# Performance work log

Hardware: AMD Instinct MI355X
Metric: run time of the kernel (lower is better)

The kernel has to match this reference:

```python
import math
import numpy as np
import jax, jax.numpy as jnp
from jax import lax

D_MODEL = 1024
BATCH = 16
SEQ = 256
DEPTH = 2
DEC_BATCH = 2
DEC_SEQ = 1024
PAST_LEN = 512

GRID_W = 64
Q_BLOCK = 128
EPS = 1e-6
ROPE_BASE = 10000.0

MLA_HEADS = 8
MLA_Q_RANK = 256
MLA_KV_RANK = 128
MLA_NOPE = 64
MLA_ROPE = 32
MLA_V = 64
MLA_QK = MLA_NOPE + MLA_ROPE
RET_HEADS = 4
RET_DK = 64
RET_DV = 128
RET_CHUNK = 64
DIFF_HEADS = 4
DIFF_DH = 64
DIFF_W = DIFF_HEADS * 2 * DIFF_DH
RWKV_HEADS = 8
RWKV_HS = 64
RWKV_W = RWKV_HEADS * RWKV_HS
RWKV_W_LORA = 64
RWKV_A_LORA = 64
RWKV_G_LORA = 128
D_FF = 2816

EVEN_SIZES = (MLA_Q_RANK, MLA_KV_RANK, MLA_ROPE, RET_HEADS * RET_DK, RET_HEADS * RET_DK, RET_HEADS * RET_DV, RET_HEADS * RET_DV)
EVEN_IN = sum(EVEN_SIZES)
RWKV_SIZES = (RWKV_W, RWKV_W, RWKV_W, RWKV_W_LORA, RWKV_W_LORA, RWKV_A_LORA, RWKV_A_LORA, RWKV_G_LORA)
RWKV_IN = sum(RWKV_SIZES)
ODD_SIZES = (DIFF_W, DIFF_W, DIFF_W, RWKV_IN)
ODD_IN = sum(ODD_SIZES)


def rms_norm(x, g):
    xf = x.astype(jnp.float32)
    y = xf * lax.rsqrt(jnp.mean(jnp.square(xf), axis=-1, keepdims=True) + EPS)
    return (y * g.astype(jnp.float32)).astype(x.dtype)


def split_cols(x, sizes):
    idx = np.cumsum(sizes)[:-1].tolist()
    return jnp.split(x, idx, axis=-1)


def modulation(cond, ada_w, ada_b):
    m = (jax.nn.silu(cond) @ ada_w + ada_b)[:, None, :]
    return jnp.split(m, 6, axis=-1)


def axial_rope(row, col, rot_dim):
    n_freq = rot_dim // 4
    inv = ROPE_BASE ** (-jnp.arange(n_freq, dtype=jnp.float32) / n_freq)
    ang = jnp.concatenate([row.astype(jnp.float32)[:, None] * inv, col.astype(jnp.float32)[:, None] * inv], -1)
    return jnp.cos(ang), jnp.sin(ang)


def apply_rope(x, cos, sin):
    shape = (x.shape[1],) + (1,) * (x.ndim - 3) + (cos.shape[-1],)
    cos, sin = cos.reshape(shape), sin.reshape(shape)
    xf = x.astype(jnp.float32)
    x1, x2 = xf[..., 0::2], xf[..., 1::2]
    out = jnp.stack([x1 * cos - x2 * sin, x1 * sin + x2 * cos], -1).reshape(x.shape)
    return out.astype(x.dtype)


def rope_tail(x, cos, sin):
    r = 2 * cos.shape[-1]
    return jnp.concatenate([x[..., :-r], apply_rope(x[..., -r:], cos, sin)], -1)


def centred_neighbours(x):
    xp = jnp.pad(x, ((0, 0), (1, 1), (0, 0)))
    return 0.5 * (xp[:, :-2] + xp[:, 2:])


def dwconv3(x, w, b):
    xp = jnp.pad(x, ((0, 0), (1, 1), (0, 0)))
    return xp[:, :-2] * w[0] + x * w[1] + xp[:, 2:] * w[2] + b


def attend_blocks(q, k, v):
    b, nq, h, dq = q.shape
    nb = nq // Q_BLOCK
    scale = dq ** -0.5
    qb = jnp.moveaxis(q.reshape(b, nb, Q_BLOCK, h, dq), 1, 0)

    def one_block(qi):
        s = jnp.einsum('bqhd,bkhd->bhqk', qi, k).astype(jnp.float32) * scale
        p = jax.nn.softmax(s, axis=-1).astype(v.dtype)
        return jnp.einsum('bhqk,bkhe->bqhe', p, v)

    o = lax.map(one_block, qb)
    return jnp.moveaxis(o, 0, 1).reshape(b, nq, h, v.shape[-1])


def diff_attend_blocks(q, k, v, lam):
    b, nq, h, _, d = q.shape
    nb = nq // Q_BLOCK
    scale = d ** -0.5
    qb = jnp.moveaxis(q.reshape(b, nb, Q_BLOCK, h, 2, d), 1, 0)

    def one_block(qi):
        s = jnp.einsum('bqhcd,bkhcd->bchqk', qi, k).astype(jnp.float32) * scale
        p = jax.nn.softmax(s, axis=-1)
        w = (p[:, 0] - lam * p[:, 1]).astype(v.dtype)
        return jnp.einsum('bhqk,bkhe->bqhe', w, v)

    o = lax.map(one_block, qb)
    return jnp.moveaxis(o, 0, 1).reshape(b, nq, h, v.shape[-1])


def retention_chunks(q, k, v, log_g, s0):
    b, n, h, _ = q.shape
    dv = v.shape[-1]
    nc = n // RET_CHUNK

    def chunks(t):
        return jnp.moveaxis(t.astype(jnp.float32).reshape(b, nc, RET_CHUNK, h, t.shape[-1]), 1, 0)

    pos = jnp.arange(RET_CHUNK, dtype=jnp.float32)
    diff = pos[:, None] - pos[None, :]
    intra = jnp.where(diff >= 0, jnp.exp(log_g[:, None, None] * jnp.maximum(diff, 0.0)), 0.0)
    q_dec = jnp.exp(log_g[None, :] * (pos[:, None] + 1.0))
    k_dec = jnp.exp(log_g[None, :] * (RET_CHUNK - 1.0 - pos[:, None]))
    c_dec = jnp.exp(log_g * RET_CHUNK)

    def step(state, inp):
        qc, kc, vc = inp
        scores = jnp.einsum('bihd,bjhd->bhij', qc, kc) * intra
        o = jnp.einsum('bhij,bjhe->bihe', scores, vc) + jnp.einsum('bihd,bhde->bihe', qc * q_dec[:, :, None], state)
        state = state * c_dec[:, None, None] + jnp.einsum('bjhd,bjhe->bhde', kc * k_dec[:, :, None], vc)
        return state, o

    state, o = lax.scan(step, s0.astype(jnp.float32), (chunks(q), chunks(k), chunks(v)))
    return jnp.moveaxis(o, 0, 1).reshape(b, n, h, dv), state


def retention_bidir(q, k, v, decay_logit, s0f, s0b):
    log_g = -jax.nn.softplus(-decay_logit.astype(jnp.float32))
    o_f, s_f = retention_chunks(q, k, v, log_g[0], s0f)
    o_b, s_b = retention_chunks(q[:, ::-1], k[:, ::-1], v[:, ::-1], log_g[1], s0b)
    return o_f + o_b[:, ::-1], s_f, s_b


def rwkv7_scan(r, decay, k, v, kk, a, s0):
    def step(state, inp):
        r_t, w_t, k_t, v_t, kk_t, a_t = inp
        sa = jnp.einsum('bhvk,bhk->bhv', state, kk_t)
        state = (state * w_t[:, :, None, :] - sa[..., None] * (kk_t * a_t)[:, :, None, :]
                 + v_t[..., None] * k_t[:, :, None, :])
        return state, jnp.einsum('bhvk,bhk->bhv', state, r_t)

    xs = tuple(jnp.moveaxis(t, 1, 0) for t in (r, decay, k, v, kk, a))
    state, y = lax.scan(step, s0.astype(jnp.float32), xs)
    return jnp.moveaxis(y, 0, 1), state


def rwkv_inputs(p, mu, w0, w_up, a0, a_up, g_up, k_k, k_a):
    b, n, _ = p.shape
    p = p + (centred_neighbours(p) - p) * mu
    r, k, v, wdf, wdb, adf, adb, gd = split_cols(p, RWKV_SIZES)
    hs = (b, n, RWKV_HEADS, RWKV_HS)
    r, k, v = (t.astype(jnp.float32).reshape(hs) for t in (r, k, v))
    kk = k * k_k.reshape(RWKV_HEADS, RWKV_HS)
    kk = kk * lax.rsqrt(jnp.sum(kk * kk, axis=-1, keepdims=True) + EPS)
    g = jax.nn.sigmoid(gd) @ g_up
    dirs = []
    for d, (wd, ad) in enumerate(((wdf, adf), (wdb, adb))):
        pre = (w0[d] + jnp.tanh(wd) @ w_up[d]).astype(jnp.float32)
        decay = jnp.exp(-jnp.exp(-jax.nn.softplus(-pre) - 0.5)).reshape(hs)
        a = jax.nn.sigmoid((a0[d] + ad @ a_up[d]).astype(jnp.float32)).reshape(hs)
        k_d = k * (1.0 + (a - 1.0) * k_a.reshape(RWKV_HEADS, RWKV_HS))
        dirs.append((decay, a, k_d))
    return r, v, kk, g, dirs


def rwkv_mix(rw, s0f, s0b, r_k, gn):
    r, v, kk, g, dirs = rw
    (w_f, a_f, k_f), (w_b, a_b, k_b) = dirs
    b, n = r.shape[:2]
    y_f, s_f = rwkv7_scan(r, w_f, k_f, v, kk, a_f, s0f)
    y_b, s_b = rwkv7_scan(r[:, ::-1], w_b[:, ::-1], k_b[:, ::-1], v[:, ::-1], kk[:, ::-1], a_b[:, ::-1], s0b)
    y = rms_norm(y_f + y_b[:, ::-1], gn.reshape(RWKV_HEADS, RWKV_HS))
    bonus = (jnp.sum(r * k_f * r_k, -1, keepdims=True) + jnp.sum(r * k_b * r_k, -1, keepdims=True)) * v
    return (y + bonus).reshape(b, n, RWKV_W) * g, s_f, s_b


def mla_keys_values(ckv, krope, w_ukv, kn):
    b, n, _ = ckv.shape
    kv = (ckv @ w_ukv).reshape(b, n, MLA_HEADS, MLA_NOPE + MLA_V)
    k_nope, v = kv[..., :MLA_NOPE], kv[..., MLA_NOPE:]
    k_rope = jnp.broadcast_to(krope[:, :, None, :], (b, n, MLA_HEADS, MLA_ROPE))
    return rms_norm(jnp.concatenate([k_nope, k_rope], -1), kn), v


def even_inputs(h, pe):
    w_in, q_norm, kv_norm, w_uq, w_ukv, qn, kn = pe[:7]
    b, n, _ = h.shape
    cq, ckv, krope, rq, rk, rv, rg = split_cols(h @ w_in, EVEN_SIZES)
    q = rms_norm((rms_norm(cq, q_norm) @ w_uq).reshape(b, n, MLA_HEADS, MLA_QK), qn)
    ckv = rms_norm(ckv, kv_norm)
    k, v = mla_keys_values(ckv, krope, w_ukv, kn)
    rq = rq.reshape(b, n, RET_HEADS, RET_DK)
    rk = rk.reshape(b, n, RET_HEADS, RET_DK) * (RET_DK ** -0.5)
    rv = rv.reshape(b, n, RET_HEADS, RET_DV)
    return q, k, v, ckv, krope, rq, rk, rv, rg


def even_output(mla_o, ret_o, rg, ret_gn, dtype):
    b, n = mla_o.shape[:2]
    ret = jax.nn.silu(rg) * rms_norm(ret_o, ret_gn.reshape(RET_HEADS, RET_DV)).reshape(b, n, -1)
    return jnp.concatenate([mla_o.reshape(b, n, -1).astype(dtype), ret.astype(dtype)], -1)


def even_context(h, pe):
    q, k, v, ckv, krope, rq, rk, rv, rg = even_inputs(h, pe)
    mla_o = attend_blocks(q, k, v)
    s0 = jnp.zeros((h.shape[0], RET_HEADS, RET_DK, RET_DV), jnp.float32)
    ret_o, s_f, s_b = retention_bidir(rq, rk, rv, pe[7], s0, s0)
    out = even_output(mla_o, ret_o, rg, pe[8], h.dtype)
    return out, ckv, krope, jnp.stack([s_f, s_b], 1).astype(h.dtype)


def even_latent(h, ckv_c, krope_c, st, pe, cos, sin):
    q, k, v, _, _, rq, rk, rv, rg = even_inputs(h, pe)
    q, k = rope_tail(q, cos, sin), rope_tail(k, cos, sin)
    k_c, v_c = mla_keys_values(ckv_c, krope_c, pe[4], pe[6])
    mla_o = attend_blocks(q, jnp.concatenate([k, k_c], 1), jnp.concatenate([v, v_c], 1))
    ret_o, _, _ = retention_bidir(rq, rk, rv, pe[7], st[:, 0], st[:, 1])
    return even_output(mla_o, ret_o, rg, pe[8], h.dtype)


def odd_inputs(h, po):
    w_in, qn, kn = po[:3]
    b, n, _ = h.shape
    dq, dk, dv, p = split_cols(h @ w_in, ODD_SIZES)
    q = rms_norm(dq.reshape(b, n, DIFF_HEADS, 2, DIFF_DH), qn)
    k = rms_norm(dk.reshape(b, n, DIFF_HEADS, 2, DIFF_DH), kn)
    v = dv.reshape(b, n, DIFF_HEADS, 2 * DIFF_DH)
    rw = rwkv_inputs(p, *po[5:13])
# ... rest of the reference not shown
```

## Files before the change

kernel.hip:

```cpp
#include <hip/hip_runtime.h>
#include <cstdio>
#include <cstdint>

#define LAS __attribute__((address_space(3)))
typedef unsigned short bf16_t;
typedef short bf16x8 __attribute__((ext_vector_type(8)));
typedef short bf16x4 __attribute__((ext_vector_type(4)));
typedef float f32x4 __attribute__((ext_vector_type(4)));
typedef float f32x2 __attribute__((ext_vector_type(2)));
typedef unsigned u32x2 __attribute__((ext_vector_type(2)));
typedef unsigned u32x4 __attribute__((ext_vector_type(4)));

#define REP_MASK 0u
#define ATT_REP 0
#define SCAN_REP 0
#ifndef CHUNKED_SCAN
#define CHUNKED_SCAN 1
#endif
#ifndef ONE_LAUNCH
#define ONE_LAUNCH 1
#endif

constexpr int NTHREADS = 512;
constexpr int LDS_BYTES = 144 * 1024;
// ... 303 lines not shown
#define PG8_BAR __builtin_amdgcn_s_barrier()
#define PG8_SCHED __builtin_amdgcn_sched_barrier(0)
#define PG8_UA(u) ((const char*)g.A + (size_t)(u).pm * 2 * hstepA + (size_t)(u).ks * g.Ksp * 2)
#define PG8_UB(u) ((const char*)g.Bt + (size_t)(u).pn * 2 * hstepB + (size_t)(u).ks * g.Ksp * 2)
    BUnit cur, nxt; int ui = 0;
    if (!big_next(g, 0, F.G, F.bid, cur)) return;
    f32x4 acc[2][2][4][2];
#pragma unroll
    for (int a = 0; a < 2; ++a)
#pragma unroll
        for (int b = 0; b < 2; ++b)
#pragma unroll
            for (int m = 0; m < 4; ++m)
#pragma unroll
                for (int n = 0; n < 2; ++n) acc[a][b][m][n] = (f32x4){0.f, 0.f, 0.f, 0.f};
    bf16x8 At[4][2], B0[2][2], B1[2][2];
    const char* cA = PG8_UA(cur); const char* cB = PG8_UB(cur);
    PG8_STAGE(PG8_SB(0, 0), cB, voffB); PG8_STAGE(PG8_SB(0, 1), cB + hstepB, voffB); PG8_STAGE(PG8_SA(0, 0), cA, voffA); PG8_STAGE(PG8_SA(0, 1), cA + hstepA, voffA);
    if (wr == 1) PG8_BAR;
    PG8_WAIT_V(2); PG8_BAR;
    PG8_STAGE(PG8_SB(1, 0), cB + kstep, voffB); PG8_STAGE(PG8_SA(1, 0), cA + kstep, voffA); PG8_STAGE(PG8_SB(1, 1), cB + hstepB + kstep, voffB);
    PG8_WAIT_V(6); PG8_BAR;
    for (;;) {
        const bool has_next = big_next(g, ui + 1, F.G, F.bid, nxt);
        const char* nA = has_next ? PG8_UA(nxt) : cA; const char* nB = has_next ? PG8_UB(nxt) : cB;
        for (int t = 0; t < nt; t += 2) {
            const bool last = (t == nt - 2);
            const char* a1 = cA + (size_t)(t + 1) * kstep;
            const char* a2 = last ? nA : cA + (size_t)(t + 2) * kstep; const char* b2 = last ? nB : cB + (size_t)(t + 2) * kstep;
            const char* a3 = a2 + kstep; const char* b3 = b2 + kstep;
            PG8_LDB(B0, 0, 0); PG8_LDB(B1, 0, 1); PG8_SCHED; PG8_LDA(At, 0, 0); PG8_STAGE(PG8_SA(1, 1), a1 + hstepA, voffA);
            PG8_WAIT_V(8); PG8_WAIT_L(0); PG8_BAR; PG8_MMA(0, 0, At, B0); PG8_MMA(0, 1, At, B1); PG8_BAR; PG8_SCHED;
            PG8_LDA(At, 0, 1); PG8_STAGE(PG8_SB(0, 0), b2, voffB); PG8_STAGE(PG8_SB(0, 1), b2 + hstepB, voffB); PG8_STAGE(PG8_SA(0, 0), a2, voffA);
            PG8_WAIT_V(8); PG8_WAIT_L(0); PG8_BAR; PG8_MMA(1, 0, At, B0); PG8_MMA(1, 1, At, B1); PG8_BAR; PG8_SCHED;
            PG8_LDB(B0, 1, 0); PG8_LDB(B1, 1, 1); PG8_SCHED; PG8_LDA(At, 1, 0); PG8_STAGE(PG8_SA(0, 1), a2 + hstepA, voffA);
            PG8_WAIT_V(8); PG8_WAIT_L(0); PG8_BAR; PG8_MMA(0, 0, At, B0); PG8_MMA(0, 1, At, B1); PG8_BAR; PG8_SCHED;
            PG8_LDA(At, 1, 1); PG8_STAGE(PG8_SB(1, 0), b3, voffB); PG8_STAGE(PG8_SB(1, 1), b3 + hstepB, voffB); PG8_STAGE(PG8_SA(1, 0), a3, voffA);
            PG8_WAIT_V(8); PG8_WAIT_L(0); PG8_BAR; PG8_MMA(1, 0, At, B0); PG8_MMA(1, 1, At, B1); PG8_BAR; PG8_SCHED;
        }
        if (wr == 0) PG8_BAR;
        {
            const int row0 = cur.pm * 256 + wr * 64 + fr, col0 = cur.pn * 256 + wc * 32 + (PERM ? 8 : 4) * fq;
#pragma unroll
            for (int ai = 0; ai < 2; ++ai)
#pragma unroll
                for (int m = 0; m < 4; ++m)
#pragma unroll
                    for (int bj = 0; bj < 2; ++bj) {
                        if constexpr (PERM) E.e8(row0 + ai * 128 + m * 16, col0 + bj * 128, acc[ai][bj][m][0], acc[ai][bj][m][1], cur.ks);
                        else {
#pragma unroll
                            for (int n = 0; n < 2; ++n) E(row0 + ai * 128 + m * 16, col0 + bj * 128 + n * 16, acc[ai][bj][m][n], cur.ks);
                        }
                    }
        }
        if (!has_next) break;
#pragma unroll
        for (int a = 0; a < 2; ++a)
#pragma unroll
            for (int b = 0; b < 2; ++b)
#pragma unroll
                for (int m = 0; m < 4; ++m)
#pragma unroll
                    for (int n = 0; n < 2; ++n) acc[a][b][m][n] = (f32x4){0.f, 0.f, 0.f, 0.f};
        cur = nxt; cA = nA; cB = nB; ++ui;
        if (wr == 1) PG8_BAR;
    }
    PG8_WAIT_V(0);
    PG8_BAR;
#undef PG8_SA
#undef PG8_SB
#undef PG8_STAGE
#undef PG8_LDA
#undef PG8_LDB
#undef PG8_MMA
#undef PG8_WAIT_V
#undef PG8_WAIT_L
#undef PG8_BAR
#undef PG8_SCHED
#undef PG8_UA
#undef PG8_UB
}

struct CvtJob { const float* src; bf16_t* dst; int K, N, Npad, tiles; };
__device__ __forceinline__ void cvt_tile(const Frame& F, const CvtJob& j, int t) {
    LAS float* tile = (LAS float*)F.lds;
    const int tk = j.K / 64, kt = t % tk, ntile = t / tk, k0 = kt * 64, n0 = ntile * 64;
    const int tid = F.tid;
    {
        const int r = tid >> 4, c4 = (tid & 15) * 4;
#pragma unroll
        for (int i = 0; i < 2; ++i) {
            const int kr = r + 32 * i;
            f32x4 v = (f32x4){0.f, 0.f, 0.f, 0.f};
            if (n0 + c4 < j.N) v = *(const f32x4*)(j.src + (size_t)(k0 + kr) * j.N + n0 + c4);
            tile[kr * 65 + c4 + 0] = v[0]; tile[kr * 65 + c4 + 1] = v[1]; tile[kr * 65 + c4 + 2] = v[2]; tile[kr * 65 + c4 + 3] = v[3];
        }
    }
    __syncthreads();
    {
        const int n = tid >> 3, kq = (tid & 7) * 8;
        u32x4 w;
        w.x = pack2(tile[(kq + 0) * 65 + n], tile[(kq + 1) * 65 + n]); w.y = pack2(tile[(kq + 2) * 65 + n], tile[(kq + 3) * 65 + n]);
        w.z = pack2(tile[(kq + 4) * 65 + n], tile[(kq + 5) * 65 + n]); w.w = pack2(tile[(kq + 6) * 65 + n], tile[(kq + 7) * 65 + n]);
        *(u32x4*)(j.dst + (size_t)(n0 + n) * j.K + k0 + kq) = w;
    }
    __syncthreads();
}

__device__ __forceinline__ void cvt_group(const Frame& F, const PRef& p, int group, int bfirst, int nb, int rot0) {
    if (F.bid < bfirst || F.bid >= bfirst + nb) return;
    unsigned char* ws = p.ws();
    const int vb = F.bid - bfirst;
    int rot = rot0;
#define CVT(srcp, dstoff, K_, N_, Npad_) do { CvtJob jb; jb.src = (srcp); jb.dst = (bf16_t*)(ws + (dstoff)); jb.K = (K_); jb.N = (N_); jb.Npad = (Npad_); jb.tiles = ((K_) / 64) * ((Npad_) / 64); \
        for (int t = (vb + nb - (rot % nb)) % nb; t < jb.tiles; t += nb) cvt_tile(F, jb, t); rot += jb.tiles; } while (0)
    if (group == 0) {
        CVT(p.in(19), WS_WAIN, 1024, 1952, 2048);
        CVT(p.in(22), WS_WUQ, 256, 768, 768);
        CVT(p.in(23), WS_WUKV, 128, 1024, 1024);
    } else if (group == 1) {
        CVT(p.in(14), WS_WOUT, 1024, 1024, 1024);
        CVT(p.in(15), WS_WUP, 1024, 5632, 5632);
    } else if (group == 3) {
        CVT(p.in(18), WS_WDN, 2816, 1024, 1024);
    } else {
        CVT(p.in(28), WS_WBIN, 1024, 3456, 3584);
        CVT(p.in(14) + (size_t)1024 * 1024, WS_WOUT + (size_t)1024 * 1024 * 2, 1024, 1024, 1024);
        CVT(p.in(15) + (size_t)1024 * 5632, WS_WUP + (size_t)5632 * 1024 * 2, 1024, 5632, 5632);
        CVT(p.in(18) + (size_t)2816 * 1024, WS_WDN + (size_t)1024 * 2816 * 2, 2816, 1024, 1024);
        CVT(p.in(35), WS_WWUP, 64, 512, 512);
        CVT(p.in(35) + 64 * 512, WS_WWUP + 512 * 64 * 2, 64, 512, 512);
        CVT(p.in(37), WS_WAUP, 64, 512, 512);
        CVT(p.in(37) + 64 * 512, WS_WAUP + 512 * 64 * 2, 64, 512, 512);
        CVT(p.in(38), WS_WGUP, 128, 512, 512);
    }
#undef CVT
}
__device__ __forceinline__ void phase_prep(const Frame& F, const PRef& p) {
    unsigned char* ws = p.ws();
    {
        LAS float* sc = (LAS float*)F.lds;
        LAS float* red = sc + 3 * 1024;
        for (int i = F.tid; i < 3 * 1024; i += NTHREADS) {
            const int c = i >> 10, k = i & 1023;
            const float v = c == 0 ? p.in(9)[k] : p.in(8)[(c - 1) * 1024 + k];
            sc[i] = siluf_(v);
        }
        __syncthreads();
        float* mod = (float*)(ws + WS_MOD);
        FOR_UNITS(u, 192, 0) {
            const int l = u / 96, n0 = (u % 96) * 64, col = F.tid & 63, kg = F.tid >> 6;
            const float* w = p.in(10) + (size_t)l * 1024 * 6144 + (size_t)(kg * 128) * 6144 + n0 + col;
            float a0 = 0.f, a1 = 0.f, a2 = 0.f;
#pragma unroll 8
            for (int k = 0; k < 128; ++k) { const float wv = w[(size_t)k * 6144]; const int kk = kg * 128 + k; a0 += sc[kk] * wv; a1 += sc[1024 + kk] * wv; a2 += sc[2048 + kk] * wv; }
            red[(kg * 3 + 0) * 64 + col] = a0; red[(kg * 3 + 1) * 64 + col] = a1; red[(kg * 3 + 2) * 64 + col] = a2;
            __syncthreads();
            if (F.tid < 192) {
                const int c = F.tid >> 6, cc = F.tid & 63; float s = 0.f;
#pragma unroll
                for (int q = 0; q < 8; ++q) s += red[(q * 3 + c) * 64 + cc];
                mod[(size_t)(l * 3 + c) * 6144 + n0 + cc] = s + p.in(11)[l * 6144 + n0 + cc];
            }
            __syncthreads();
        }
    }
    cvt_group(F, p, 0, 0, F.G, 192);
}

__device__ __forceinline__ void phase_norm(const Frame& F, const float* xa, const float* xb, const bf16_t* part, const float* gate, float* xout,
                                           const float* g, const float* sc, const float* sh, bf16_t* hb, bool do_norm) {
    const int nw = F.G * 8;
    for (int row = F.bid * 8 + F.wave; row < NTOK; row += nw) {
        const float* x = row < NCTX ? xa + (size_t)row * 1024 : xb + (size_t)(row - NCTX) * 1024;
        const int c = cond_of(row);
        f32x4 v[4]; float ss = 0.f;
#pragma unroll
        for (int i = 0; i < 4; ++i) {
            const int col = i * 256 + F.lane * 4;
            v[i] = *(const f32x4*)(x + col);
            if (part) {
                const u32x2 q0 = *(const u32x2*)(part + (size_t)row * 1024 + col), q1 = *(const u32x2*)(part + (size_t)NTOK * 1024 + (size_t)row * 1024 + col);
                const f32x4 ps = (f32x4){bf2f(q0.x & 0xffffu) + bf2f(q1.x & 0xffffu), bf2f(q0.x >> 16) + bf2f(q1.x >> 16), bf2f(q0.y & 0xffffu) + bf2f(q1.y & 0xffffu), bf2f(q0.y >> 16) + bf2f(q1.y >> 16)};
                const f32x4 gt = *(const f32x4*)(gate + c * 6144 + col);
                v[i] = v[i] + gt * ps;
                *(f32x4*)(xout + (size_t)row * 1024 + col) = v[i];
            }
            ss += v[i][0] * v[i][0] + v[i][1] * v[i][1] + v[i][2] * v[i][2] + v[i][3] * v[i][3];
        }
        if (!do_norm) continue;
        ss = wave_sum(ss);
        const float rstd = rsqrtf(ss * (1.0f / 1024.0f) + EPS);
#pragma unroll
        for (int i = 0; i < 4; ++i) {
            const int col = i * 256 + F.lane * 4;
            const f32x4 gg = *(const f32x4*)(g + col), s1 = *(const f32x4*)(sc + c * 6144 + col), s0 = *(const f32x4*)(sh + c * 6144 + col);
            f32x4 h;
// ... 1033 lines not shown

constexpr int NPHASE = 26;
#ifndef PH_ONLY
#define PH_ONLY -1
#endif
#if ONE_LAUNCH
#define SEAM() xcd_barrier(bar)
#else
#define SEAM() do {} while (0)
#endif
#define IN(k) (lo <= (k) && (k) < hi && (PH_ONLY < 0 || (k) == PH_ONLY))
#define END(k) do { if (IN((k) + 1)) SEAM(); } while (0)
#ifndef REP_MASK
#define REP_MASK 0u
#endif
#define REPS(k) for (int rep_ = 0; rep_ < 1 + (int)(((unsigned)REP_MASK >> (k)) & 1u); ++rep_, __syncthreads())

constexpr size_t WS_PARTA = WS_BIG;
constexpr size_t WS_PARTD = WS_U;
static_assert(WS_PARTD + (size_t)2 * NTOK * 1024 * 4 <= WS_ACT, "down-projection slabs overlap ACT");
template <int l>
__device__ __forceinline__ void layer_phases(const Frame& F, const PRef& p, const int lo, const int hi, const XcdBarrier bar) {
    constexpr int pb = 1 + l * 12;
    if (IN(pb + 0)) { REPS(pb + 0) {
        unsigned char* ws = p.ws(); const float* ml = (const float*)(ws + WS_MOD) + (size_t)l * 3 * 6144;
        if (l == 0) phase_norm(F, p.in(0), p.in(1), nullptr, nullptr, nullptr, p.in(12), ml + 1024, ml + 0, (bf16_t*)(ws + WS_HB), true);
        else { float* xbuf = p.out(); phase_norm(F, xbuf, xbuf + (size_t)NCTX * 1024, (const bf16_t*)(ws + WS_PARTD), (const float*)(ws + WS_MOD) + 5120, xbuf, p.in(12) + 1024, ml + 1024, ml + 0, (bf16_t*)(ws + WS_HB), true); }
        } END(pb + 0); }
    if (IN(pb + 1)) { REPS(pb + 1) {
        unsigned char* ws = p.ws();
        if (l == 0) { BigDesc g{(const bf16_t*)(ws + WS_HB), (const bf16_t*)(ws + WS_WAIN), 1024, 1024, 24, 8, 1, 1024}; EpiF32WT E{wt_rsrc(ws + WS_P0, (size_t)NTOK * 2048 * 4), 2048}; gemm_big<false>(F, g, E); if (F.G == 256) cvt_group(F, p, 1, 192, 64, 0); else cvt_group(F, p, 1, 0, F.G, 0); }
        else {
            { BigDesc g{(const bf16_t*)(ws + WS_HB), (const bf16_t*)(ws + WS_WBIN), 1024, 1024, 24, F.G == 256 ? 10 : 14, 1, 1024}; EpiF32WT E{wt_rsrc(ws + WS_P1, (size_t)NTOK * 3584 * 4), 3584}; gemm_big<false>(F, g, E); }
            if (F.G == 256) {
                GemmDesc g{(const bf16_t*)(ws + WS_HB), (const bf16_t*)(ws + WS_WBIN) + (size_t)2560 * 1024, 1024, 1024, NTOK, 896, 1024}; EpiF32 E{(float*)(ws + WS_P1) + 2560, 3584, 896};
                if (F.bid >= 240) gemm_s(F, g, E, 0, F.bid - 240, 16, 48);
                else { gemm_s(F, g, E, 0, 48 + F.bid, 1, 49 + F.bid); if (F.bid < 48) gemm_s(F, g, E, 0, 288 + F.bid, 1, 289 + F.bid); }
            }
        }
        } END(pb + 1);
    }
    if (IN(pb + 2)) { REPS(pb + 2) { if (l == 0) phase_l0_tok(F, p); else phase_l1_tok(F, p); } END(pb + 2); }
    if (IN(pb + 3)) { REPS(pb + 3) {
        unsigned char* ws = p.ws();
        if (l == 0) {
            { GemmDesc g{(const bf16_t*)(ws + WS_CQN), (const bf16_t*)(ws + WS_WUQ), 256, 256, NTOK, 768, 256}; EpiF32 E{(float*)(ws + WS_QRAW), 768, 768}; gemm_s(F, g, E, 0); }
            { GemmDesc g{(const bf16_t*)(ws + WS_CKVN), (const bf16_t*)(ws + WS_WUKV), 128, 128, NKROW, 1024, 128}; EpiF32 E{(float*)(ws + WS_KVRAW), 1024, 1024}; gemm_s(F, g, E, 48 * 6); }
            phase_l0_prefix(F, p, 48 * 6 + 56 * 8);
        } else {
            const bf16_t* TW = (const bf16_t*)(ws + WS_TW); const bf16_t* AD = (const bf16_t*)(ws + WS_AD); const bf16_t* SG = (const bf16_t*)(ws + WS_SG);
            float* DEC = (float*)(ws + WS_DEC); float* AA = (float*)(ws + WS_AA);
            { GemmDesc g{TW, (const bf16_t*)(ws + WS_WWUP), 128, 64, NTOK, 512, 64}; EpiDecay E{DEC, p.in(34)}; gemm_s(F, g, E, 0); }
            { GemmDesc g{TW + 64, (const bf16_t*)(ws + WS_WWUP) + 512 * 64, 128, 64, NTOK, 512, 64}; EpiDecay E{DEC + (size_t)NTOK * 512, p.in(34) + 512}; gemm_s(F, g, E, 192); }
            { GemmDesc g{AD, (const bf16_t*)(ws + WS_WAUP), 128, 64, NTOK, 512, 64}; EpiSigm E{AA, p.in(36)}; gemm_s(F, g, E, 384); }
            { GemmDesc g{AD + 64, (const bf16_t*)(ws + WS_WAUP) + 512 * 64, 128, 64, NTOK, 512, 64}; EpiSigm E{AA + (size_t)NTOK * 512, p.in(36) + 512}; gemm_s(F, g, E, 576); }
            { GemmDesc g{SG, (const bf16_t*)(ws + WS_WGUP), 128, 128, NTOK, 512, 128}; EpiF32 E{(float*)(ws + WS_GG), 512, 512}; gemm_s(F, g, E, 768); }
            phase_l1_mix(F, p);
        }
        } END(pb + 3);
    }
    if (l == 0 && IN(pb + 4)) { REPS(pb + 4) { phase_l0_qkv(F, p); } END(pb + 4); }
    if (IN(pb + 5)) { REPS(pb + 5) { if (l == 0) phase_l0_mix(F, p); else {
#if CHUNKED_SCAN
            phase_l1_scanc(F, p);
#else
            phase_l1_scan(F, p);
#endif
        } } END(pb + 5); }
    if (l == 1 && IN(pb + 6)) { REPS(pb + 6) { phase_l1_comb(F, p); } END(pb + 6); }
    if (IN(pb + 7)) { REPS(pb + 7) {
        unsigned char* ws = p.ws();
        BigDesc g{(const bf16_t*)(ws + WS_OB), (const bf16_t*)(ws + WS_WOUT) + (size_t)l * 1024 * 1024, 1024, 1024, 24, 4, 2, 512};
        EpiPartWT E{wt_rsrc(ws + WS_PARTA, (size_t)2 * NTOK * 1024 * 2), (size_t)NTOK * 1024}; gemm_big<true>(F, g, E);
        if (l == 0) { if (F.G == 256) cvt_group(F, p, 3, 192, 64, 0); else cvt_group(F, p, 3, 0, F.G, 0); }
        } END(pb + 7);
    }
    if (IN(pb + 8)) { REPS(pb + 8) {
        unsigned char* ws = p.ws(); const float* ml = (const float*)(ws + WS_MOD) + (size_t)l * 3 * 6144; float* xbuf = p.out();
        const float* xa = l == 0 ? p.in(0) : xbuf; const float* xb = l == 0 ? p.in(1) : xbuf + (size_t)NCTX * 1024;
        phase_norm(F, xa, xb, (const bf16_t*)(ws + WS_PARTA), ml + 2048, xbuf, p.in(13) + l * 1024, ml + 4096, ml + 3072, (bf16_t*)(ws + WS_HB), true); } END(pb + 8); }
    if (IN(pb + 9)) { REPS(pb + 9) {
        unsigned char* ws = p.ws();
        const bf16_t* wup = (const bf16_t*)(ws + WS_WUP) + (size_t)l * 5632 * 1024;
        { BigDesc g{(const bf16_t*)(ws + WS_HB), wup, 1024, 1024, 24, 21, 1, 1024}; EpiBf16WT E{wt_rsrc(ws + WS_U, (size_t)NTOK * 5632 * 2), 5632}; gemm_big<true>(F, g, E); }
        {
            GemmDesc g{(const bf16_t*)(ws + WS_HB), wup + (size_t)5376 * 1024, 1024, 1024, NTOK, 256, 1024}; EpiBf16 E{(bf16_t*)(ws + WS_U) + 5376, 5632, 256};
            if (F.G == 256) { if (F.bid >= 248) gemm_s(F, g, E, 0, F.bid - 248, 8, 16); else if (F.bid < 80) gemm_s(F, g, E, 0, 16 + F.bid, 1, 17 + F.bid); }
            else gemm_s(F, g, E, 0);
        }
        } END(pb + 9);
    }
    if (IN(pb + 10)) { REPS(pb + 10) { phase_gate(F, p, l); } END(pb + 10); }
    if (IN(pb + 11)) { REPS(pb + 11) {
        unsigned char* ws = p.ws();
        BigDesc g{(const bf16_t*)(ws + WS_ACT), (const bf16_t*)(ws + WS_WDN) + (size_t)l * 1024 * 2816, 2816, 2816, 24, 4, 2, 1408};
        EpiPartWT E{wt_rsrc(ws + WS_PARTD, (size_t)2 * NTOK * 1024 * 2), (size_t)NTOK * 1024}; gemm_big<true>(F, g, E);
        if (l == 0) { if (F.G == 256) cvt_group(F, p, 2, 192, 64, 0); else cvt_group(F, p, 2, 0, F.G, 0); }
        } END(pb + 11);
    }
}

__global__ void __launch_bounds__(NTHREADS, 2) fwd_kernel(Params kp) {
    extern __shared__ __attribute__((aligned(16))) unsigned char lds_raw[];
    Frame F;
    F.lds = (LAS unsigned char*)lds_raw + LDS_WORK;
    F.tid = threadIdx.x; F.lane = F.tid & 63; F.wave = __builtin_amdgcn_readfirstlane(F.tid >> 6); F.G = gridDim.x; F.bid = blockIdx.x;
    {
        LAS unsigned* pw = (LAS unsigned*)((LAS unsigned char*)lds_raw + 64);
        if (F.tid < (int)(sizeof(Params) / 4)) pw[F.tid] = ((const unsigned*)&kp)[F.tid];
        if (F.tid < 4) ((LAS unsigned*)((LAS unsigned char*)lds_raw))[F.tid] = 0u;
    }
    __syncthreads();
    PRef p; p.w = (const LAS unsigned*)((LAS unsigned char*)lds_raw + 64);
    const int lo = kp.ph_lo, hi = kp.ph_hi;
    XcdBarrier bar; bar.bar = nullptr; bar.x = 0; bar.st = nullptr;
#if ONE_LAUNCH
    bar = xcd_barrier_post((unsigned*)(p.ws() + WS_BAR), (volatile LAS unsigned*)((LAS unsigned char*)lds_raw));
#endif
#ifdef EXTRA_BARS
    for (int i_ = 0; i_ < EXTRA_BARS; ++i_) SEAM();
#endif
    if (IN(0)) { REPS(0) { phase_prep(F, p); } END(0); }
    layer_phases<0>(F, p, lo, hi, bar);
    layer_phases<1>(F, p, lo, hi, bar);
    if (IN(25)) {
        unsigned char* ws = p.ws(); float* xbuf = p.out();
        phase_norm(F, xbuf, xbuf + (size_t)NCTX * 1024, (const bf16_t*)(ws + WS_PARTD), (const float*)(ws + WS_MOD) + 3 * 6144 + 5120, xbuf, nullptr, nullptr, nullptr, nullptr, false);
    }
}

extern "C" void kernel_launch(void* const* d_in, const int* in_sizes, int n_in, void* d_out, int out_size, void* d_ws, size_t ws_size, hipStream_t stream) {
    static int grid = 0;
    if (grid == 0) {
        if (n_in != 43 || (size_t)out_size != OUT_END || ws_size < WS_END) { fprintf(stderr, "kernel_launch: unexpected shapes: n_in %d out %d ws %zu (need %zu)\n", n_in, out_size, ws_size, (size_t)WS_END); grid = -1; return; }
        int dev = 0, cus = 0, per_cu = 0;
        if (hipGetDevice(&dev) != hipSuccess || hipDeviceGetAttribute(&cus, hipDeviceAttributeMultiprocessorCount, dev) != hipSuccess) { grid = -1; return; }
        if (hipFuncSetAttribute((const void*)fwd_kernel, hipFuncAttributeMaxDynamicSharedMemorySize, LDS_BYTES) != hipSuccess) { fprintf(stderr, "kernel_launch: hipFuncSetAttribute failed\n"); grid = -1; return; }
        if (hipOccupancyMaxActiveBlocksPerMultiprocessor(&per_cu, (const void*)fwd_kernel, NTHREADS, LDS_BYTES) != hipSuccess || per_cu < 1) { fprintf(stderr, "kernel_launch: occupancy query says %d blocks per CU\n", per_cu); grid = -1; (void)hipGetLastError(); return; }
        grid = cus;
    }
    if (grid < 0) return;
    Params p{};
    for (int i = 0; i < 43; ++i) p.in[i] = (const float*)d_in[i];
    p.out = (float*)d_out; p.ws = (unsigned char*)d_ws;
#if ONE_LAUNCH
    (void)hipMemsetAsync((char*)d_ws + WS_BAR, 0, 16384, stream);
    p.ph_lo = 0; p.ph_hi = NPHASE;
    void* args[] = {&p};
    hipError_t e = hipLaunchCooperativeKernel((const void*)fwd_kernel, dim3(grid), dim3(NTHREADS), args, LDS_BYTES, stream);
    if (e != hipSuccess) fprintf(stderr, "cooperative launch failed: %s (grid %d)\n", hipGetErrorString(e), grid);
#else
    for (int ph = 0; ph < NPHASE; ++ph) {
        p.ph_lo = ph; p.ph_hi = ph + 1;
        hipLaunchKernelGGL(fwd_kernel, dim3(grid), dim3(NTHREADS), LDS_BYTES, stream, p);
    }
#endif
}
```

Baseline: 932.1 us.

## Fuse ConvFFN up-projection GEMM with depthwise conv and SiLU gate epilogue

Replaces the separate up-projection GEMM (big tiles plus a tail GEMM) and the following gate phase with one GEMM whose epilogue applies the 3-tap depthwise conv, bias, SiLU and gating from LDS, writing the activation directly. The up-projection weight is permuted during bf16 conversion so each 256-column tile holds matching gate and value halves. Row tiles overlap by halo rows so the conv neighbours are available, which adds some redundant GEMM work. The goal is to remove the round trip of the intermediate U tensor through memory and one phase/barrier.

```diff
diff --git a/kernel.hip b/kernel.hip
--- a/kernel.hip
+++ b/kernel.hip
@@ -409,7 +409,144 @@
 #undef PG8_UB
 }
 
-struct CvtJob { const float* src; bf16_t* dst; int K, N, Npad, tiles; };
+__device__ __forceinline__ void upgate_tile(int pm, int& rowbase, int& vlo, int& vhi, bool& first, bool& last) {
+    if (pm < 16) { rowbase = pm * 256; vlo = 0; vhi = 255; first = true; last = true; return; }
+    const int s = (pm - 16) / 5, i = (pm - 16) % 5;
+    const int start = i == 0 ? 0 : (i == 1 ? 254 : (i == 2 ? 508 : (i == 3 ? 762 : 768)));
+    rowbase = NCTX + s * 1024 + start; first = i == 0; last = i == 4;
+    vlo = i == 0 ? 0 : (i == 4 ? 249 : 1); vhi = i == 4 ? 255 : 254;
+}
+__device__ __forceinline__ void gemm_upgate(const Frame& F, const bf16_t* A, const bf16_t* Bt, const float* cw, const float* cb, bf16_t* ACT) {
+    LAS unsigned char* lds = F.lds;
+    const int tid = F.tid, wid = F.wave, lane = F.lane, wr = wid >> 2, wc = wid & 3, fr = lane & 15, fq = lane >> 4;
+    constexpr int K = 1024, nt = K / 64, UP = 528;
+    BigDesc g{A, Bt, K, K, 26, 22, 1, K};
+    unsigned voffA[2], voffB[2];
+#pragma unroll
+    for (int i = 0; i < 2; ++i) { int R, C; stage_rc(tid * 16 + i * 8192, R, C); voffA[i] = (unsigned)(R * K + C) * 2u; voffB[i] = voffA[i]; }
+    const size_t kstep = (size_t)(64 * 2), hstep = (size_t)128 * K * 2;
+    const unsigned ldsw = (unsigned)wid * 1024u;
+    const int aoff = lds_byte(wr * 64 + fr, fq * 8), boff = lds_byte(wc * 32 + fr, fq * 8);
+#define PG8_SA(b, h) (((b) * 2 + (h)) * HTB)
+#define PG8_SB(b, h) ((4 + (b) * 2 + (h)) * HTB)
+#define PG8_STAGE(bufoff, gbase, voff) do { _Pragma("unroll") for (int _i = 0; _i < 2; ++_i) \
+        __builtin_amdgcn_global_load_lds((const unsigned*)((const char*)(gbase) + (voff)[_i]), (LAS unsigned*)(lds + (bufoff) + ldsw + _i * 8192), 16, 0, 0); } while (0)
+#define PG8_LDA(dst, b, h) do { _Pragma("unroll") for (int m = 0; m < 4; ++m) _Pragma("unroll") for (int k = 0; k < 2; ++k) dst[m][k] = *(const LAS bf16x8*)(lds + PG8_SA(b, h) + aoff + m * 2048 + k * 1024); } while (0)
+#define PG8_LDB(dst, b, h) do { _Pragma("unroll") for (int n = 0; n < 2; ++n) _Pragma("unroll") for (int k = 0; k < 2; ++k) dst[n][k] = *(const LAS bf16x8*)(lds + PG8_SB(b, h) + boff + n * 2048 + k * 1024); } while (0)
+#define PG8_MMA(ai, bj, At, Bt_) do { __builtin_amdgcn_s_setprio(1); _Pragma("unroll") for (int m = 0; m < 4; ++m) _Pragma("unroll") for (int n = 0; n < 2; ++n) _Pragma("unroll") for (int k = 0; k < 2; ++k) \
+        acc[ai][bj][m][n] = __builtin_amdgcn_mfma_f32_16x16x32_bf16(Bt_[n][k], At[m][k], acc[ai][bj][m][n], 0, 0, 0); __builtin_amdgcn_s_setprio(0); } while (0)
+#define PG8_WAIT_V(n) asm volatile("s_waitcnt vmcnt(" #n ")" ::: "memory")
+#define PG8_WAIT_L(n) asm volatile("s_waitcnt lgkmcnt(" #n ")" ::: "memory")
+#define PG8_BAR __builtin_amdgcn_s_barrier()
+#define PG8_SCHED __builtin_amdgcn_sched_barrier(0)
+    for (int ui = 0;; ++ui) {
+        BUnit cur;
+        if (!big_next(g, ui, F.G, F.bid, cur)) break;
+        int rowbase; { int a_, b_; bool c_, d_; upgate_tile(cur.pm, rowbase, a_, b_, c_, d_); }
+        f32x4 acc[2][2][4][2];
+#pragma unroll
+        for (int a = 0; a < 2; ++a)
+#pragma unroll
+            for (int b = 0; b < 2; ++b)
+#pragma unroll
+                for (int m = 0; m < 4; ++m)
+#pragma unroll
+                    for (int n = 0; n < 2; ++n) acc[a][b][m][n] = (f32x4){0.f, 0.f, 0.f, 0.f};
+        bf16x8 At[4][2], B0[2][2], B1[2][2];
+        const char* cA = (const char*)A + (size_t)rowbase * K * 2; const char* cB = (const char*)Bt + (size_t)cur.pn * 2 * hstep;
+        PG8_STAGE(PG8_SB(0, 0), cB, voffB); PG8_STAGE(PG8_SB(0, 1), cB + hstep, voffB); PG8_STAGE(PG8_SA(0, 0), cA, voffA); PG8_STAGE(PG8_SA(0, 1), cA + hstep, voffA);
+        if (wr == 1) PG8_BAR;
+        PG8_WAIT_V(2); PG8_BAR;
+        PG8_STAGE(PG8_SB(1, 0), cB + kstep, voffB); PG8_STAGE(PG8_SA(1, 0), cA + kstep, voffA); PG8_STAGE(PG8_SB(1, 1), cB + hstep + kstep, voffB);
+        PG8_WAIT_V(6); PG8_BAR;
+        for (int t = 0; t < nt; t += 2) {
+            const bool last = (t == nt - 2);
+            const char* a1 = cA + (size_t)(t + 1) * kstep;
+            const char* a2 = last ? cA : cA + (size_t)(t + 2) * kstep; const char* b2 = last ? cB : cB + (size_t)(t + 2) * kstep;
+            const char* a3 = a2 + kstep; const char* b3 = b2 + kstep;
+            PG8_LDB(B0, 0, 0); PG8_LDB(B1, 0, 1); PG8_SCHED; PG8_LDA(At, 0, 0); PG8_STAGE(PG8_SA(1, 1), a1 + hstep, voffA);
+            PG8_WAIT_V(8); PG8_WAIT_L(0); PG8_BAR; PG8_MMA(0, 0, At, B0); PG8_MMA(0, 1, At, B1); PG8_BAR; PG8_SCHED;
+            PG8_LDA(At, 0, 1); PG8_STAGE(PG8_SB(0, 0), b2, voffB); PG8_STAGE(PG8_SB(0, 1), b2 + hstep, voffB); PG8_STAGE(PG8_SA(0, 0), a2, voffA);
+            PG8_WAIT_V(8); PG8_WAIT_L(0); PG8_BAR; PG8_MMA(1, 0, At, B0); PG8_MMA(1, 1, At, B1); PG8_BAR; PG8_SCHED;
+            PG8_LDB(B0, 1, 0); PG8_LDB(B1, 1, 1); PG8_SCHED; PG8_LDA(At, 1, 0); PG8_STAGE(PG8_SA(0, 1), a2 + hstep, voffA);
+            PG8_WAIT_V(8); PG8_WAIT_L(0); PG8_BAR; PG8_MMA(0, 0, At, B0); PG8_MMA(0, 1, At, B1); PG8_BAR; PG8_SCHED;
+            PG8_LDA(At, 1, 1); PG8_STAGE(PG8_SB(1, 0), b3, voffB); PG8_STAGE(PG8_SB(1, 1), b3 + hstep, voffB); PG8_STAGE(PG8_SA(1, 0), a3, voffA);
+            PG8_WAIT_V(8); PG8_WAIT_L(0); PG8_BAR; PG8_MMA(1, 0, At, B0); PG8_MMA(1, 1, At, B1); PG8_BAR; PG8_SCHED;
+        }
+        if (wr == 0) PG8_BAR;
+        PG8_WAIT_V(0); PG8_BAR;
+        asm volatile("" ::: "memory");
+#pragma unroll
+        for (int ai = 0; ai < 2; ++ai)
+#pragma unroll
+            for (int m = 0; m < 4; ++m)
+#pragma unroll
+                for (int bj = 0; bj < 2; ++bj)
+#pragma unroll
+                    for (int n = 0; n < 2; ++n) {
+                        const f32x4 v = acc[ai][bj][m][n]; u32x2 w; w.x = pack2(v[0], v[1]); w.y = pack2(v[2], v[3]);
+                        *(LAS u32x2*)(lds + (ai * 128 + wr * 64 + m * 16 + fr) * UP + (bj * 128 + wc * 32 + n * 16 + 4 * fq) * 2) = w;
+                    }
+        __syncthreads();
+        __builtin_amdgcn_sched_barrier(0);
+        int vlo, vhi; { int rb_; bool c_, d_; upgate_tile(cur.pm, rb_, vlo, vhi, c_, d_); }
+        {
+            const int c = (tid & 15) * 8, r0 = (tid >> 4) * 8;
+            const int ca = cur.pn * 128 + c, cbn = 2816 + cur.pn * 128 + c;
+            float wa[3][8], wb[3][8], ba8[8], bb8[8];
+#pragma unroll
+            for (int q = 0; q < 2; ++q) {
+#pragma unroll
+                for (int tp = 0; tp < 3; ++tp) {
+                    const f32x4 x = *(const f32x4*)(cw + tp * 5632 + ca + q * 4), y = *(const f32x4*)(cw + tp * 5632 + cbn + q * 4);
+#pragma unroll
+                    for (int jj = 0; jj < 4; ++jj) { wa[tp][q * 4 + jj] = x[jj]; wb[tp][q * 4 + jj] = y[jj]; }
+                }
+                const f32x4 x = *(const f32x4*)(cb + ca + q * 4), y = *(const f32x4*)(cb + cbn + q * 4);
+#pragma unroll
+                for (int jj = 0; jj < 4; ++jj) { ba8[q * 4 + jj] = x[jj]; bb8[q * 4 + jj] = y[jj]; }
+            }
+            const bf16x8 z = (bf16x8){0, 0, 0, 0, 0, 0, 0, 0};
+            bf16x8 ap, bp, ac, bc, an, bn;
+            {
+                const bool hp0 = r0 > 0;
+                ap = hp0 ? *(const LAS bf16x8*)(lds + (r0 - 1) * UP + c * 2) : z; bp = hp0 ? *(const LAS bf16x8*)(lds + (r0 - 1) * UP + (128 + c) * 2) : z;
+                ac = *(const LAS bf16x8*)(lds + r0 * UP + c * 2); bc = *(const LAS bf16x8*)(lds + r0 * UP + (128 + c) * 2);
+            }
+#pragma unroll 1
+            for (int i = 0; i < 8; ++i) {
+                const int r = r0 + i;
+                const bool hn = r < 255;
+                an = hn ? *(const LAS bf16x8*)(lds + (r + 1) * UP + c * 2) : z; bn = hn ? *(const LAS bf16x8*)(lds + (r + 1) * UP + (128 + c) * 2) : z;
+                if (r >= vlo && r <= vhi) {
+                    float ov[8];
+#pragma unroll
+                    for (int e = 0; e < 8; ++e) {
+                        const float ua = bf2f((unsigned short)ap[e]) * wa[0][e] + bf2f((unsigned short)ac[e]) * wa[1][e] + bf2f((unsigned short)an[e]) * wa[2][e] + ba8[e];
+                        const float ub = bf2f((unsigned short)bp[e]) * wb[0][e] + bf2f((unsigned short)bc[e]) * wb[1][e] + bf2f((unsigned short)bn[e]) * wb[2][e] + bb8[e];
+                        ov[e] = siluf_(ua) * ub;
+                    }
+                    u32x4 w; w.x = pack2(ov[0], ov[1]); w.y = pack2(ov[2], ov[3]); w.z = pack2(ov[4], ov[5]); w.w = pack2(ov[6], ov[7]);
+                    *(u32x4*)(ACT + (size_t)(rowbase + r) * 2816 + ca) = w;
+                }
+                ap = ac; bp = bc; ac = an; bc = bn;
+            }
+        }
+        __syncthreads();
+    }
+#undef PG8_SA
+#undef PG8_SB
+#undef PG8_STAGE
+#undef PG8_LDA
+#undef PG8_LDB
+#undef PG8_MMA
+#undef PG8_WAIT_V
+#undef PG8_WAIT_L
+#undef PG8_BAR
+#undef PG8_SCHED
+}
+
+struct CvtJob { const float* src; bf16_t* dst; int K, N, Npad, tiles, upperm; };
 __device__ __forceinline__ void cvt_tile(const Frame& F, const CvtJob& j, int t) {
     LAS float* tile = (LAS float*)F.lds;
     const int tk = j.K / 64, kt = t % tk, ntile = t / tk, k0 = kt * 64, n0 = ntile * 64;
@@ -430,7 +567,8 @@
         u32x4 w;
         w.x = pack2(tile[(kq + 0) * 65 + n], tile[(kq + 1) * 65 + n]); w.y = pack2(tile[(kq + 2) * 65 + n], tile[(kq + 3) * 65 + n]);
         w.z = pack2(tile[(kq + 4) * 65 + n], tile[(kq + 5) * 65 + n]); w.w = pack2(tile[(kq + 6) * 65 + n], tile[(kq + 7) * 65 + n]);
-        *(u32x4*)(j.dst + (size_t)(n0 + n) * j.K + k0 + kq) = w;
+        const int drow = j.upperm ? (n0 < 2816 ? (n0 >> 7) * 256 + (n0 & 127) : ((n0 - 2816) >> 7) * 256 + 128 + ((n0 - 2816) & 127)) + n : n0 + n;
+        *(u32x4*)(j.dst + (size_t)drow * j.K + k0 + kq) = w;
     }
     __syncthreads();
 }
@@ -440,7 +578,7 @@
     unsigned char* ws = p.ws();
     const int vb = F.bid - bfirst;
     int rot = rot0;
-#define CVT(srcp, dstoff, K_, N_, Npad_) do { CvtJob jb; jb.src = (srcp); jb.dst = (bf16_t*)(ws + (dstoff)); jb.K = (K_); jb.N = (N_); jb.Npad = (Npad_); jb.tiles = ((K_) / 64) * ((Npad_) / 64); \
+#define CVT(srcp, dstoff, K_, N_, Npad_) do { CvtJob jb; jb.src = (srcp); jb.dst = (bf16_t*)(ws + (dstoff)); jb.K = (K_); jb.N = (N_); jb.Npad = (Npad_); jb.tiles = ((K_) / 64) * ((Npad_) / 64); jb.upperm = ((N_) == 5632); \
         for (int t = (vb + nb - (rot % nb)) % nb; t < jb.tiles; t += nb) cvt_tile(F, jb, t); rot += jb.tiles; } while (0)
     if (group == 0) {
         CVT(p.in(19), WS_WAIN, 1024, 1952, 2048);
@@ -1640,15 +1778,9 @@
     if (IN(pb + 9)) { REPS(pb + 9) {
         unsigned char* ws = p.ws();
         const bf16_t* wup = (const bf16_t*)(ws + WS_WUP) + (size_t)l * 5632 * 1024;
-        { BigDesc g{(const bf16_t*)(ws + WS_HB), wup, 1024, 1024, 24, 21, 1, 1024}; EpiBf16WT E{wt_rsrc(ws + WS_U, (size_t)NTOK * 5632 * 2), 5632}; gemm_big<true>(F, g, E); }
-        {
-            GemmDesc g{(const bf16_t*)(ws + WS_HB), wup + (size_t)5376 * 1024, 1024, 1024, NTOK, 256, 1024}; EpiBf16 E{(bf16_t*)(ws + WS_U) + 5376, 5632, 256};
-            if (F.G == 256) { if (F.bid >= 248) gemm_s(F, g, E, 0, F.bid - 248, 8, 16); else if (F.bid < 80) gemm_s(F, g, E, 0, 16 + F.bid, 1, 17 + F.bid); }
-            else gemm_s(F, g, E, 0);
-        }
+        gemm_upgate(F, (const bf16_t*)(ws + WS_HB), wup, p.in(16) + (size_t)l * 3 * 5632, p.in(17) + (size_t)l * 5632, (bf16_t*)(ws + WS_ACT));
         } END(pb + 9);
     }
-    if (IN(pb + 10)) { REPS(pb + 10) { phase_gate(F, p, l); } END(pb + 10); }
     if (IN(pb + 11)) { REPS(pb + 11) {
         unsigned char* ws = p.ws();
         BigDesc g{(const bf16_t*)(ws + WS_ACT), (const bf16_t*)(ws + WS_WDN) + (size_t)l * 1024 * 2816, 2816, 2816, 24, 4, 2, 1408};
```

After: 920.8 us. Within noise of the previous version (-1.2%).
